# Kernel tuning notes

Hardware: AMD Instinct MI355X
Metric: run time of the kernel (lower is better)

Reference implementation:

```python
import math
import jax, jax.numpy as jnp
from jax import lax
import numpy as np

D_MODEL = 1024
BATCH = 16
SEQ = 2048
DEPTH = 2

CTX_LEN = 256
GRID_W = 64
EPS = 1e-6

MLSTM_HEADS = 4
MLSTM_HEAD_DIM = D_MODEL // 8
MLSTM_WIDTH = MLSTM_HEADS * MLSTM_HEAD_DIM
MLSTM_CHUNK = 128
FORGET_BIAS = 4.0
SGU_GROUPS = 4
SGU_WIDTH = D_MODEL // 4
SGU_CHUNK = 128
CONV_WIDTH = D_MODEL // 4
CONV_K = 31

MIX_WIDTH = MLSTM_WIDTH + SGU_WIDTH + CONV_WIDTH
FFN_HIDDEN = int(math.ceil(8 * D_MODEL / 3 / 256)) * 256

Q_OFF = 0
K_OFF = MLSTM_WIDTH
V_OFF = 2 * MLSTM_WIDTH
O_OFF = 3 * MLSTM_WIDTH
GATE_OFF = 4 * MLSTM_WIDTH
SGU_OFF = GATE_OFF + 4 * MLSTM_HEADS
CONV_OFF = SGU_OFF + 2 * SGU_WIDTH
IN_COLS = CONV_OFF + 2 * CONV_WIDTH


def rmsnorm(t, g):
    t32 = t.astype(jnp.float32)
    y = t32 * lax.rsqrt(jnp.mean(t32 * t32, axis=-1, keepdims=True) + EPS)
    return (y * g).astype(t.dtype)


def layernorm(t, g, b):
    t32 = t.astype(jnp.float32)
    mu = jnp.mean(t32, axis=-1, keepdims=True)
    d = t32 - mu
    var = jnp.mean(d * d, axis=-1, keepdims=True)
    return (d * lax.rsqrt(var + EPS) * g + b).astype(t.dtype)


def swiglu(h, w_gu, w_down):
    gate, up = jnp.split(h @ w_gu, 2, axis=-1)
    return (jax.nn.silu(gate) * up) @ w_down


def mlstm_inputs(p):
    B, L, _ = p.shape
    def heads(t):
        return t.reshape(B, L, MLSTM_HEADS, MLSTM_HEAD_DIM).transpose(0, 2, 1, 3).astype(jnp.float32)
    q = heads(p[..., Q_OFF:K_OFF])
    k = heads(p[..., K_OFF:V_OFF]) * (MLSTM_HEAD_DIM ** -0.5)
    v = heads(p[..., V_OFF:O_OFF])
    g = p[..., GATE_OFF:SGU_OFF].astype(jnp.float32).reshape(B, L, 4, MLSTM_HEADS).transpose(2, 0, 3, 1)
    gates = (g[0], jax.nn.log_sigmoid(g[1]), g[2], jax.nn.log_sigmoid(g[3]))
    return q, k, v, gates


def zero_state(batch):
    return (jnp.zeros((batch, MLSTM_HEADS, MLSTM_HEAD_DIM, MLSTM_HEAD_DIM), jnp.float32),
            jnp.zeros((batch, MLSTM_HEADS, MLSTM_HEAD_DIM), jnp.float32),
            jnp.zeros((batch, MLSTM_HEADS), jnp.float32))


def mlstm_scan(q, k, v, logi, logf, state, with_output):
    B, H, L, d = q.shape
    nc = L // MLSTM_CHUNK
    def to_chunks(t):
        t = t.reshape((B, H, nc, MLSTM_CHUNK) + t.shape[3:])
        return jnp.moveaxis(t, 2, 0)
    xs = tuple(to_chunks(t) for t in (q, k, v, logi, logf))
    order = jnp.tril(jnp.ones((MLSTM_CHUNK, MLSTM_CHUNK), bool))

    def step(carry, inp):
        C, n, m = carry
        qc, kc, vc, ic, fc = inp
        b = jnp.cumsum(fc, axis=-1)
        b_last = b[..., -1]
        w_log = b_last[..., None] - b + ic
        m_new = jnp.maximum(b_last + m, jnp.max(w_log, axis=-1))
        decay = jnp.exp(b_last + m - m_new)
        ks = kc * jnp.exp(w_log - m_new[..., None])[..., None]
        C_new = decay[..., None, None] * C + jnp.einsum('bhsk,bhsv->bhkv', ks, vc)
        n_new = decay[..., None] * n + jnp.sum(ks, axis=2)
        if not with_output:
            return (C_new, n_new, m_new), None
        a = b + m[..., None]
        Dlog = b[..., :, None] - b[..., None, :] + ic[..., None, :]
        Dlog = jnp.where(order, Dlog, -jnp.inf)
        m_t = jnp.maximum(a, jnp.max(Dlog, axis=-1))
        w_inter = jnp.exp(a - m_t)
        s = jnp.einsum('bhtk,bhsk->bhts', qc, kc) * jnp.exp(Dlog - m_t[..., None])
        num = w_inter[..., None] * jnp.einsum('bhtk,bhkv->bhtv', qc, C) + jnp.einsum('bhts,bhsv->bhtv', s, vc)
        den = w_inter * jnp.einsum('bhtk,bhk->bht', qc, n) + jnp.sum(s, axis=-1)
        h = num / jnp.maximum(jnp.abs(den), jnp.exp(-m_t))[..., None]
        return (C_new, n_new, m_new), h

    state, hs = lax.scan(step, state, xs)
    if not with_output:
        return None, state
    h = jnp.moveaxis(hs, 0, 2).reshape(B, H, L, d)
    return h, state


def _flip(t):
    return jnp.flip(t, axis=2)


def mlstm_bidir(q, k, v, gates, init_f, init_b, with_output):
    logi_f, logf_f, logi_b, logf_b = gates
    h_f, st_f = mlstm_scan(q, k, v, logi_f, logf_f, init_f, with_output)
    h_b, st_b = mlstm_scan(_flip(q), _flip(k), _flip(v), _flip(logi_b), _flip(logf_b), init_b, with_output)
    h = h_f + _flip(h_b) if with_output else None
    return h, st_f, st_b


def mlstm_post(h, o_pre, g):
    B, H, L, d = h.shape
    h = h * lax.rsqrt(jnp.mean(h * h, axis=-1, keepdims=True) + EPS)
    h = h.transpose(0, 2, 1, 3).reshape(B, L, H * d) * g
    return (h * jax.nn.sigmoid(o_pre.astype(jnp.float32))).astype(o_pre.dtype)


def chunk_sgu(z, ln_g, ln_b, w_s, b_s):
    z = jax.nn.gelu(z)
    u, v = jnp.split(z, 2, axis=-1)
    v = layernorm(v, ln_g, ln_b)
    B, L, C = v.shape
    vg = v.reshape(B, L // SGU_CHUNK, SGU_CHUNK, SGU_GROUPS, C // SGU_GROUPS)
    mixed = jnp.einsum('gpq,bnqgc->bnpgc', w_s, vg) + b_s.T[:, :, None]
    return u * mixed.reshape(B, L, C)


def dwconv1d(y, w, b):
    kw, ch = w.shape
    out = lax.conv_general_dilated(y, w.reshape(kw, 1, ch).astype(y.dtype), window_strides=(1,),
                                   padding=[(kw // 2, kw // 2)], dimension_numbers=('NWC', 'WIO', 'NWC'),
                                   feature_group_count=ch)
    return out + b


def axial_dwconv(y, w, b):
    B, L, C = y.shape
    rows = L // GRID_W
    half = C // 2
    yr = dwconv1d(y[..., :half].reshape(B * rows, GRID_W, half), w[:, :half], b[:half]).reshape(B, L, half)
    yc = y[..., half:].reshape(B, rows, GRID_W, half).transpose(0, 2, 1, 3).reshape(B * GRID_W, rows, half)
    yc = dwconv1d(yc, w[:, half:], b[half:]).reshape(B, GRID_W, rows, half).transpose(0, 2, 1, 3).reshape(B, L, half)
    return jnp.concatenate([yr, yc], axis=-1)


def conformer_conv(z, w_dw, b_dw, ln_g, ln_b, grid):
    a, g = jnp.split(z, 2, axis=-1)
    y = a * jax.nn.sigmoid(g)
    y = axial_dwconv(y, w_dw, b_dw) if grid else dwconv1d(y, w_dw, b_dw)
    return jax.nn.silu(layernorm(y, ln_g, ln_b))


def mix_groups(p, h_mlstm, mlstm_g, sgu_ln_g, sgu_ln_b, sgu_w, sgu_b, conv_w, conv_b, conv_ln_g, conv_ln_b, grid):
    y_a = mlstm_post(h_mlstm, p[..., O_OFF:GATE_OFF], mlstm_g)
    y_b = chunk_sgu(p[..., SGU_OFF:CONV_OFF], sgu_ln_g, sgu_ln_b, sgu_w, sgu_b)
    y_c = conformer_conv(p[..., CONV_OFF:IN_COLS], conv_w, conv_b, conv_ln_g, conv_ln_b, grid)
    return jnp.concatenate([y_a, y_b, y_c], axis=-1)


def setup_inputs(seed: int = 0) -> dict:
    key = jax.random.key(seed)
    ks = jax.random.split(key, 24)
    def nrm(k, shape, scale):
        return jax.random.normal(k, shape, jnp.float32) * scale
    fb = np.zeros((IN_COLS,), np.float32)
    fb[GATE_OFF + MLSTM_HEADS:GATE_OFF + 2 * MLSTM_HEADS] = FORGET_BIAS
    fb[GATE_OFF + 3 * MLSTM_HEADS:GATE_OFF + 4 * MLSTM_HEADS] = FORGET_BIAS
    return {
        'x': nrm(ks[0], (BATCH, SEQ, D_MODEL), 1.0),
        'c': nrm(ks[1], (BATCH, D_MODEL), 1.0),
        'ctx': nrm(ks[2], (BATCH, CTX_LEN, D_MODEL), 1.0),
        'c_ctx': nrm(ks[3], (D_MODEL,), 1.0),
        'w_mod': nrm(ks[4], (DEPTH, D_MODEL, 6 * D_MODEL), 0.5 * D_MODEL ** -0.5),
        'b_mod': nrm(ks[5], (DEPTH, 6 * D_MODEL), 0.02),
        'norm1_g': 1.0 + nrm(ks[6], (DEPTH, D_MODEL), 0.02),
        'w_in': nrm(ks[7], (DEPTH, D_MODEL, IN_COLS), D_MODEL ** -0.5),
        'b_in': nrm(ks[8], (DEPTH, IN_COLS), 0.02) + jnp.asarray(fb),
        'mlstm_g': 1.0 + nrm(ks[9], (DEPTH, MLSTM_WIDTH), 0.02),
        'sgu_ln_g': 1.0 + nrm(ks[10], (DEPTH, SGU_WIDTH), 0.02),
        'sgu_ln_b': nrm(ks[11], (DEPTH, SGU_WIDTH), 0.02),
        'sgu_w': nrm(ks[12], (DEPTH, SGU_GROUPS, SGU_CHUNK, SGU_CHUNK), SGU_CHUNK ** -0.5),
        'sgu_b': nrm(ks[13], (DEPTH, SGU_GROUPS, SGU_CHUNK), 0.02),
        'conv_w': nrm(ks[14], (DEPTH, CONV_K, CONV_WIDTH), CONV_K ** -0.5),
        'conv_b': nrm(ks[15], (DEPTH, CONV_WIDTH), 0.02),
        'conv_ln_g': 1.0 + nrm(ks[16], (DEPTH, CONV_WIDTH), 0.02),
        'conv_ln_b': nrm(ks[17], (DEPTH, CONV_WIDTH), 0.02),
        'w_out': nrm(ks[18], (DEPTH, MIX_WIDTH, D_MODEL), MIX_WIDTH ** -0.5),
        'norm2_g': 1.0 + nrm(ks[19], (DEPTH, D_MODEL), 0.02),
        'w_gu': nrm(ks[20], (DEPTH, D_MODEL, 2 * FFN_HIDDEN), D_MODEL ** -0.5),
        'w_down': nrm(ks[21], (DEPTH, FFN_HIDDEN, D_MODEL), FFN_HIDDEN ** -0.5),
        'final_g': 1.0 + nrm(ks[22], (D_MODEL,), 0.02),
    }


def reference(x, c, ctx, c_ctx, w_mod, b_mod, norm1_g, w_in, b_in, mlstm_g, sgu_ln_g, sgu_ln_b, sgu_w, sgu_b,
              conv_w, conv_b, conv_ln_g, conv_ln_b, w_out, norm2_g, w_gu, w_down, final_g):
    batch = x.shape[0]
    c_act = jax.nn.silu(c)
    cc_act = jax.nn.silu(c_ctx)
    xc = ctx
    for l in range(DEPTH):
        last = l == DEPTH - 1
        mod = (c_act @ w_mod[l] + b_mod[l])[:, None, :]
        modc = cc_act @ w_mod[l] + b_mod[l]
        sh1, sc1, g1, sh2, sc2, g2 = jnp.split(mod, 6, axis=-1)
        shc1, scc1, gc1, shc2, scc2, gc2 = jnp.split(modc, 6, axis=-1)

        px = (rmsnorm(x, norm1_g[l]) * (1.0 + sc1) + sh1) @ w_in[l] + b_in[l]
        pc = (rmsnorm(xc, norm1_g[l]) * (1.0 + scc1) + shc1) @ w_in[l] + b_in[l]
        qx, kx, vx, gtx = mlstm_inputs(px)
        qc, kc, vc, gtc = mlstm_inputs(pc)
        zs = zero_state(batch)
        h_c, st_f, st_b = mlstm_bidir(qc, kc, vc, gtc, zs, zs, not last)
        h_x, _, _ = mlstm_bidir(qx, kx, vx, gtx, st_f, st_b, True)

        y_x = mix_groups(px, h_x, mlstm_g[l], sgu_ln_g[l], sgu_ln_b[l], sgu_w[l], sgu_b[l],
                         conv_w[l], conv_b[l], conv_ln_g[l], conv_ln_b[l], True)
        x = x + g1 * (y_x @ w_out[l])
        x = x + g2 * swiglu(rmsnorm(x, norm2_g[l]) * (1.0 + sc2) + sh2, w_gu[l], w_down[l])

        if not last:
            y_c = mix_groups(pc, h_c, mlstm_g[l], sgu_ln_g[l], sgu_ln_b[l], sgu_w[l], sgu_b[l],
                             conv_w[l], conv_b[l], conv_ln_g[l], conv_ln_b[l], False)
            xc = xc + gc1 * (y_c @ w_out[l])
            xc = xc + gc2 * swiglu(rmsnorm(xc, norm2_g[l]) * (1.0 + scc2) + shc2, w_gu[l], w_down[l])
    return rmsnorm(x, final_g)
```

## Files before the change

kernel.hip:

```cpp
#include <hip/hip_runtime.h>
#include <cstdio>
#include <cstdint>
#ifndef MK_ONE_LAUNCH
#define MK_ONE_LAUNCH 1
#endif
namespace pg8 {
#define PG8_LAS __attribute__((address_space(3)))
typedef unsigned short bf16_t;
typedef short bf16x8 __attribute__((ext_vector_type(8)));
typedef float f32x4 __attribute__((ext_vector_type(4)));
typedef unsigned u32x4 __attribute__((ext_vector_type(4)));
constexpr int BM = 256, BK = 64, HALF = 128, HTB = HALF * BK * 2  , STAGE_BYTES = 8 * HTB, NXCD = 8, WGM = 4;

__host__ __device__ __forceinline__ int lds_byte(int r, int c) { const int st = (r >> 4) * 2 + (c >> 5), rr = r & 15, cc = c & 31, ob = rr * 64 + cc * 2; return st * 1024 + (ob ^ (((ob >> 9) & 1) << 5)); }
__host__ __device__ __forceinline__ void stage_rc(int b, int& R, int& C) { const int st = b / 1024, sb = b % 1024, swz = sb ^ (((sb >> 9) & 1) << 5); R = (st >> 1) * 16 + swz / 64; C = (st & 1) * 32 + (swz % 64) / 2; }
__host__ __device__ __forceinline__ int perm32(int rho) { const int n = rho >> 4, i = rho & 15; return 8 * (i >> 2) + 4 * n + (i & 3); }

struct Unit { int pm, pn; };
struct Gemm { const bf16_t* A; const bf16_t* Bt; int M, N, K; };

struct StaticOrder {
    int nM, nN, nwg, G, c;
    __host__ __device__ void init(int M, int N, int G_, int c_) { nM = M / BM; nN = N / BM; nwg = nM * nN; G = G_; c = c_; }
    __host__ __device__ bool next(int i, Unit& u) const {
// ... 338 lines not shown
    if ((++_sp & 255u) == 0u) { if (xb_ld(&(bar)[XB_TMO])) break; if (_sp > XB_SPIN_CAP) { atomicAdd(&(bar)[XB_TMO], 1u); break; } } } } while (0)

struct XcdBarrier {
    unsigned* bar; unsigned x;
    volatile LAS unsigned* st;
};

__device__ __forceinline__ XcdBarrier xcd_barrier_post(unsigned* bar, volatile LAS unsigned* st) {
    XcdBarrier b; b.bar = bar; b.x = xb_xcc_id(); b.st = st;
    if (threadIdx.x == 0) (void)xb_add(&bar[XB_XCNT(b.x)], 1u);
    return b;
}
__device__ __forceinline__ void xcd_barrier_complete(unsigned* bar, unsigned x, unsigned& nloc, unsigned& nx) {
    const unsigned G = gridDim.x * gridDim.y * gridDim.z;
    unsigned sum, cnt, mine, sp = 0u;
    for (;;) {
        sum = 0u; cnt = 0u; mine = 0u;
#pragma unroll
        for (unsigned j = 0; j < 16; ++j) { const unsigned c = xb_ld(&bar[XB_XCNT(j)]); sum += c; cnt += (c > 0u) ? 1u : 0u; mine = (j == x) ? c : mine; }
        if (sum == G) break;
        __builtin_amdgcn_s_sleep(1);
        if ((++sp & 255u) == 0u) { if (xb_ld(&bar[XB_TMO])) break; if (sp > XB_SPIN_CAP) { atomicAdd(&bar[XB_TMO], 1u); break; } }
    }
    nloc = mine > 0u ? mine : 1u; nx = cnt > 0u ? cnt : 1u;
}

__device__ __forceinline__ void xcd_barrier(const XcdBarrier& b) {
    asm volatile("s_waitcnt vmcnt(0)" ::: "memory");
    __syncthreads();
    if (threadIdx.x == 0) {
        unsigned* bar = b.bar;
        __builtin_amdgcn_s_waitcnt(0);
        unsigned nloc = b.st[0], nx = b.st[1];
        if (nloc == 0u) { xcd_barrier_complete(bar, b.x, nloc, nx); b.st[0] = nloc; b.st[1] = nx; }
        const unsigned old = xb_add(&bar[XB_XSUB(b.x)], 1u);
        const unsigned gen = old / nloc;
        if (old + 1u == (gen + 1u) * nloc) {
            __builtin_amdgcn_fence(__ATOMIC_RELEASE, "agent");
            asm volatile("s_waitcnt vmcnt(0)" ::: "memory");
            const unsigned og = xb_add(&bar[XB_TOP], 1u);
            const unsigned tg = og / nx;
            if (og + 1u == (tg + 1u) * nx) xb_add(&bar[XB_TOPGEN], 1u);
            else XB_SPIN(xb_ld(&bar[XB_TOPGEN]) == tg, bar);
            __builtin_amdgcn_fence(__ATOMIC_ACQUIRE, "agent");
            xb_add(&bar[XB_XGEN(b.x)], 1u);
            asm volatile("s_waitcnt vmcnt(0)" ::: "memory");
        } else {
            XB_SPIN(xb_ld(&bar[XB_XGEN(b.x)]) == gen, bar);
            __builtin_amdgcn_fence(__ATOMIC_ACQUIRE, "agent");
            asm volatile("s_waitcnt vmcnt(0)" ::: "memory");
        }
    }
    __syncthreads();
}

struct Args { const float* in[23]; float* out; unsigned char* ws; int ph_lo, ph_hi; };
enum { I_X = 0, I_C, I_CTX, I_CCTX, I_WMOD, I_BMOD, I_N1G, I_WIN, I_BIN, I_MG, I_SLG, I_SLB, I_SW, I_SB, I_CW, I_CB, I_CLG, I_CLB, I_WOUT, I_N2G, I_WGU, I_WDOWN, I_FG };

__device__ __forceinline__ int win_src_col(int n) {
    if (n < 2048) return n;
    if (n < 2560) return n + 16;
    if (n < 3072) { const int j = n - 2560, tile = j >> 8, jj = j & 255; return 2576 + (jj >> 7) * 256 + tile * 128 + (jj & 127); }
    if (n < 3088) return 2048 + (n - 3072);
    return -1;
}
__device__ __forceinline__ int wgu_src_col(int n) { const int tile = n >> 8, jj = n & 255; return (jj >> 7) * FF + tile * 128 + (jj & 127); }

__device__ __forceinline__ void transpose_item(const float* W, int K, int Nsrc, bf16* WT, int n0, int srcc0, int nvalid, int k0, LAS float* scr, int lane) {
    const int c4 = (lane & 7) * 4, r8 = lane >> 3;
    f32x4 v[8];
#pragma unroll
    for (int i = 0; i < 8; ++i) { v[i] = (f32x4){0.f, 0.f, 0.f, 0.f}; if (srcc0 >= 0 && c4 < nvalid) v[i] = *(const f32x4*)(W + (size_t)(k0 + 8 * i + r8) * Nsrc + srcc0 + c4); }
#pragma unroll
    for (int i = 0; i < 8; ++i) { LAS float* d = scr + (8 * i + r8) * 33 + c4; d[0] = v[i].x; d[1] = v[i].y; d[2] = v[i].z; d[3] = v[i].w; }
    LDS_WAIT(); asm volatile("" ::: "memory");
    const int c8 = lane & 7;
#pragma unroll
    for (int j = 0; j < 4; ++j) { const int n = (lane >> 3) + 8 * j; const LAS float* s = scr + (8 * c8) * 33 + n;
        v4u o; o.x = pk2(s[0 * 33], s[1 * 33]); o.y = pk2(s[2 * 33], s[3 * 33]); o.z = pk2(s[4 * 33], s[5 * 33]); o.w = pk2(s[6 * 33], s[7 * 33]);
        *(v4u*)(WT + (size_t)(n0 + n) * K + k0 + 8 * c8) = o; }
    LDS_WAIT(); asm volatile("" ::: "memory");
}

__device__ __forceinline__ void gemv17_cols(const LAS float* SL, LAS float* RED, const float* W, int N, int j0, int tid) {
    const int lane = tid & 63, wave = __builtin_amdgcn_readfirstlane(tid >> 6);
    const int j = j0 + lane; const bool ok = j < N;
    float acc[17];
#pragma unroll
    for (int r = 0; r < 17; ++r) acc[r] = 0.f;
    const float* wp = W + (size_t)(wave * 128) * N + (ok ? j : 0);
    const LAS float* sp = SL + wave * 128 * 20;
#pragma unroll 1
    for (int k0 = 0; k0 < 128; k0 += 16) {
    float wv[16];
#pragma unroll
    for (int kk = 0; kk < 16; ++kk) wv[kk] = ok ? wp[(size_t)(k0 + kk) * N] : 0.f;
#pragma unroll
    for (int kk = 0; kk < 16; ++kk) { const int k = k0 + kk; const float w = wv[kk];
        const LAS f32x4* s4 = (const LAS f32x4*)(sp + k * 20);
        const f32x4 a = s4[0], b = s4[1], c = s4[2], d = s4[3]; const float e = sp[k * 20 + 16];
        acc[0] += a.x * w; acc[1] += a.y * w; acc[2] += a.z * w; acc[3] += a.w * w; acc[4] += b.x * w; acc[5] += b.y * w; acc[6] += b.z * w; acc[7] += b.w * w;
        acc[8] += c.x * w; acc[9] += c.y * w; acc[10] += c.z * w; acc[11] += c.w * w; acc[12] += d.x * w; acc[13] += d.y * w; acc[14] += d.z * w; acc[15] += d.w * w; acc[16] += e * w; }
    }
#pragma unroll
    for (int r = 0; r < 17; ++r) RED[(wave * 17 + r) * 64 + lane] = acc[r];
}
__device__ __forceinline__ float gemv17_sum(const LAS float* RED, int e) {
    float s = 0.f;
#pragma unroll
    for (int w = 0; w < 8; ++w) s += RED[w * 17 * 64 + e];
    return s;
}

__device__ __forceinline__ void phase_prologue(const Args& a, LAS unsigned char* lds, int G, int tid, int lane, int wave) {
    unsigned char* ws = a.ws;
    LAS float* scr = (LAS float*)(lds + wave * 16384);
    const int gw = blockIdx.x * NWAVES + wave, NGW = G * NWAVES;
    constexpr int I_IN = 16 * (NIN / 32), I_OUT = 16 * 32, I_GU = 16 * (NGU / 32), I_DN = (FF / 64) * 32, I_LAYER = I_IN + I_OUT + I_GU + I_DN;
    for (int it = gw; it < 2 * I_LAYER; it += NGW) {
        const int l = it / I_LAYER; int r = it % I_LAYER;
        unsigned char* wl = ws + WS_W + (size_t)l * W_LAYER;
        if (r < I_IN) { const int kb = r / (NIN / 32), nb = r % (NIN / 32), n0 = nb * 32, sc = win_src_col(n0);
            transpose_item(a.in[I_WIN] + (size_t)l * D * NIN_O, D, NIN_O, (bf16*)(wl + WO_IN), n0, sc, n0 == 3072 ? 16 : 32, kb * 64, scr, lane); continue; }
        r -= I_IN;
        if (r < I_OUT) { const int kb = r / 32, nb = r % 32;
            transpose_item(a.in[I_WOUT] + (size_t)l * D * D, D, D, (bf16*)(wl + WO_OUT), nb * 32, nb * 32, 32, kb * 64, scr, lane); continue; }
        r -= I_OUT;
        if (r < I_GU) { const int kb = r / (NGU / 32), nb = r % (NGU / 32), n0 = nb * 32;
            transpose_item(a.in[I_WGU] + (size_t)l * D * NGU, D, NGU, (bf16*)(wl + WO_GU), n0, wgu_src_col(n0), 32, kb * 64, scr, lane); continue; }
        r -= I_GU;
        { const int kb = r / 32, nb = r % 32;
            transpose_item(a.in[I_WDOWN] + (size_t)l * FF * D, FF, D, (bf16*)(wl + WO_DOWN), nb * 32, nb * 32, 32, kb * 64, scr, lane); }
    }
    for (int e = blockIdx.x * NTHREADS + tid; e < 2 * NIN; e += G * NTHREADS) { const int l = e / NIN, n = e % NIN, s = win_src_col(n);
        ((float*)(ws + WS_BIN))[e] = s >= 0 ? a.in[I_BIN][l * NIN_O + s] : 0.f; }
    for (int e = blockIdx.x * NTHREADS + tid; e < 2 * 4 * 128 * 128; e += G * NTHREADS) ((bf16*)(ws + WS_SWB))[e] = (bf16)f2bf(a.in[I_SW][e]);
    __syncthreads();
    LAS float* SL = (LAS float*)lds; LAS float* RED = SL + 1024 * 20;
    float* MOD = (float*)(ws + WS_MOD);
    bool filled = false;
    for (int it = blockIdx.x; it < 2 * 96; it += G) {
        const int l = it / 96, j0 = (it % 96) * 64;
        if (!filled) { for (int e = tid; e < 17 * 1024; e += NTHREADS) { const int r = e >> 10, k = e & 1023; const float cv = r < 16 ? a.in[I_C][r * D + k] : a.in[I_CCTX][k]; SL[k * 20 + r] = cv * fsigmoid(cv); } filled = true; }
        __syncthreads();
        gemv17_cols(SL, RED, a.in[I_WMOD] + (size_t)l * D * MODW, MODW, j0, tid);
        __syncthreads();
        for (int e = tid; e < 17 * 64; e += NTHREADS) { const int r = e >> 6, j = j0 + (e & 63); MOD[(size_t)(l * 17 + r) * MODW + j] = gemv17_sum(RED, e) + a.in[I_BMOD][l * MODW + j]; }
    }
    __syncthreads();
}

__device__ __forceinline__ int wgu_dst_col(int c) { const int half = c >= FF ? 1 : 0, cc = c - half * FF; return (cc >> 7) * 256 + half * 128 + (cc & 127); }
__device__ __forceinline__ int win_dst_col(int c) {
    if (c < 2048) return c;
    if (c < 2064) return 3072 + (c - 2048);
    if (c < 2576) return c - 16;
    const int cc = c - 2576, half = cc >> 8, w = cc & 255; return 2560 + (w >> 7) * 256 + half * 128 + (w & 127);
}
__device__ __forceinline__ void phase_shifts(const Args& a, LAS unsigned char* lds, int G, int tid) {
    unsigned char* ws = a.ws; const float* MOD = (const float*)(ws + WS_MOD);
    for (int e = blockIdx.x * NTHREADS + tid; e < 2 * 2 * 17 * 1024; e += G * NTHREADS) { const int l = e / (2 * 17 * 1024), w = (e / (17 * 1024)) & 1, r = (e >> 10) % 17, c = e & 1023;
        ((float*)(ws + WS_GS))[e] = (w ? a.in[I_N2G] : a.in[I_N1G])[l * D + c] * (1.0f + MOD[(size_t)(l * 17 + r) * MODW + (w ? 4 : 1) * D + c]); }
    LAS float* SL = (LAS float*)lds; LAS float* RED = SL + 1024 * 20;
    for (int it = blockIdx.x; it < 176 + 49; it += G) {
        const bool gu = it < 176; const int l = gu ? it / 88 : 1, j0 = gu ? (it % 88) * 64 : (it - 176) * 64;
        const int shoff = gu ? 3 * D : 0, Nsrc = gu ? NGU : NIN_O;
        __syncthreads();
        for (int e = tid; e < 17 * 1024; e += NTHREADS) { const int r = e >> 10, k = e & 1023; SL[k * 20 + r] = MOD[(size_t)(l * 17 + r) * MODW + shoff + k]; }
        __syncthreads();
        gemv17_cols(SL, RED, gu ? a.in[I_WGU] + (size_t)l * D * NGU : a.in[I_WIN] + (size_t)D * NIN_O, Nsrc, j0, tid);
        __syncthreads();
        for (int e = tid; e < 17 * 64; e += NTHREADS) { const int r = e >> 6, j = j0 + (e & 63);
            if (j < Nsrc) { const float v = gemv17_sum(RED, e);
                if (gu) ((float*)(ws + WS_SHGU))[(size_t)(l * 17 + r) * NGU + wgu_dst_col(j)] = v;
                else ((float*)(ws + WS_SHIN))[(size_t)r * NIN + win_dst_col(j)] = v + a.in[I_BIN][NIN_O + j]; } }
    }
    __syncthreads();
}

__device__ __forceinline__ void phase_norm(const float* xl, const float* xc, bf16* A, const float* g, const float* mod, int sh_off, int nrows, int G, int lane, int wave) {
    const int gw = blockIdx.x * NWAVES + wave, NGW = G * NWAVES;
    for (int r = gw; r < nrows; r += NGW) {
        const float* xr = r < ML ? xl + (size_t)r * D : xc + (size_t)(r - ML) * D;
        const float* mr = mod + (size_t)modrow_of(r) * MODW + sh_off;
        f32x4 v[4]; float s = 0.f;
#pragma unroll
        for (int j = 0; j < 4; ++j) { v[j] = ((const f32x4*)xr)[lane + 64 * j]; s += (v[j].x * v[j].x + v[j].y * v[j].y) + (v[j].z * v[j].z + v[j].w * v[j].w); }
        const float rstd = 1.0f / sqrtf(wave_sum(s) * (1.0f / D) + EPS);
        unsigned long long* o8 = (unsigned long long*)(A + (size_t)r * D) + lane;
#pragma unroll
        for (int j = 0; j < 4; ++j) { const int c = (lane + 64 * j) * 4;
            const f32x4 gg = *(const f32x4*)(g + c), sh = *(const f32x4*)(mr + c), sc = *(const f32x4*)(mr + D + c);
            const f32x4 y = v[j] * rstd * gg * (1.0f + sc) + sh;
            o8[64 * j] = (unsigned long long)pk2(y.x, y.y) | ((unsigned long long)pk2(y.z, y.w) << 32); }
    }
}

__device__ __forceinline__ void phase_final(float* x, const float* g, int G, int lane, int wave) {
    const int gw = blockIdx.x * NWAVES + wave, NGW = G * NWAVES;
    for (int r = gw; r < ML; r += NGW) {
        float* xr = x + (size_t)r * D;
        f32x4 v[4]; float s = 0.f;
#pragma unroll
        for (int j = 0; j < 4; ++j) { v[j] = ((const f32x4*)xr)[lane + 64 * j]; s += (v[j].x * v[j].x + v[j].y * v[j].y) + (v[j].z * v[j].z + v[j].w * v[j].w); }
        const float rstd = 1.0f / sqrtf(wave_sum(s) * (1.0f / D) + EPS);
#pragma unroll
        for (int j = 0; j < 4; ++j) { const f32x4 gg = ((const f32x4*)g)[lane + 64 * j]; ((f32x4*)xr)[lane + 64 * j] = v[j] * rstd * gg; }
    }
}

constexpr int TB = 16;
__device__ __forceinline__ void mlstm_scan_item(const bf16* Q, const bf16* K, const bf16* V, const float* GT, float* HS0, float* HS1, int item, bool ctx_out, LAS unsigned char* lds, int tid) {
    const int b = item >> 3, h = (item >> 1) & 3, dir = item & 1;
    const int dv = tid & 127, kq = tid >> 7;
    LAS float* kbuf = (LAS float*)lds;
    LAS float* vbuf = kbuf + TB * 128;
    LAS float* qbuf = vbuf + TB * 128;
    LAS float* ibuf = qbuf + TB * 128;
    LAS float* fbuf = ibuf + TB;
    LAS float* red = fbuf + TB;
    LAS float* redd = red + 2 * 4 * 128;
    float* HS = dir ? HS1 : HS0;
    float C[32], nn[32];
#pragma unroll
    for (int j = 0; j < 32; ++j) { C[j] = 0.f; nn[j] = 0.f; }
    float m = 0.f; int par = 0;
    for (int s0 = 0; s0 < CTXL + SEQ; s0 += TB) {
        const bool isctx = s0 < CTXL; const int len = isctx ? CTXL : SEQ, i0 = isctx ? s0 : s0 - CTXL;
        const int rbase = isctx ? ML + b * CTXL : b * SEQ;
        for (int e = tid; e < TB * 384; e += NTHREADS) { const int tok = e / 384, c = e % 384, which = c >> 7, d = c & 127;
            const int t = dir ? (len - 1 - (i0 + tok)) : (i0 + tok); const size_t off = (size_t)(rbase + t) * HW + h * 128 + d;
            const bf16* src = which == 0 ? K : which == 1 ? V : Q;
            (which == 0 ? kbuf : which == 1 ? vbuf : qbuf)[tok * 128 + d] = bf2f(src[off]); }
        if (tid < TB) { const int t = dir ? (len - 1 - (i0 + tid)) : (i0 + tid); const float* gp = GT + (size_t)(rbase + t) * 16 + dir * 8 + h;
            const float iv = gp[0], fv = gp[4];
            ibuf[tid] = iv; fbuf[tid] = fminf(fv, 0.f) - log1pf(__expf(-fabsf(fv))); }
        __syncthreads();
        const bool wr_out = !isctx || ctx_out;
        for (int tok = 0; tok < TB; ++tok) {
            const float it = ibuf[tok], lf = fbuf[tok];
            const float mn = fmaxf(lf + m, it), aa = __expf(lf + m - mn), bc = __expf(it - mn); m = mn;
            const float vv = vbuf[tok * 128 + dv] * bc;
            float part = 0.f, dpart = 0.f;
            const LAS float* kp = kbuf + tok * 128 + kq * 32; const LAS float* qp = qbuf + tok * 128 + kq * 32;
#pragma unroll
            for (int j = 0; j < 32; ++j) { const float kk = kp[j], qq = qp[j];
                C[j] = aa * C[j] + kk * vv; part += C[j] * qq;
                nn[j] = aa * nn[j] + bc * kk; dpart += nn[j] * qq; }
            red[(par * 4 + kq) * 128 + dv] = part; if (dv == 0) redd[par * 4 + kq] = dpart;
            __syncthreads();
            if (tid < 128 && wr_out) {
                const float num = (red[(par * 4 + 0) * 128 + tid] + red[(par * 4 + 1) * 128 + tid]) + (red[(par * 4 + 2) * 128 + tid] + red[(par * 4 + 3) * 128 + tid]);
                const float den = (redd[par * 4 + 0] + redd[par * 4 + 1]) + (redd[par * 4 + 2] + redd[par * 4 + 3]);
// ... 493 lines not shown
        const int r = 4 * r4 + tq;
        f32x4 x[4];
#pragma unroll
        for (int c = 0; c < 4; ++c) x[c] = *(const f32x4*)(CV + (size_t)r * 256 + l16 * 16 + 4 * c);
        float s = 0.f;
#pragma unroll
        for (int c = 0; c < 4; ++c) s += (x[c].x + x[c].y) + (x[c].z + x[c].w);
        ROW_SUM16(s);
        const float mu = s * (1.0f / 256.0f); float vs = 0.f;
#pragma unroll
        for (int c = 0; c < 4; ++c) { x[c] = x[c] - mu; vs += (x[c].x * x[c].x + x[c].y * x[c].y) + (x[c].z * x[c].z + x[c].w * x[c].w); }
        ROW_SUM16(vs);
        const float rs = 1.0f / sqrtf(vs * (1.0f / 256.0f) + EPS);
        unsigned o[8];
#pragma unroll
        for (int c = 0; c < 4; ++c) { f32x4 y = x[c] * rs * gg[c] + bb[c];
            y.x *= fsigmoid(y.x); y.y *= fsigmoid(y.y); y.z *= fsigmoid(y.z); y.w *= fsigmoid(y.w);
            o[2 * c] = cvtpk(y.x, y.y); o[2 * c + 1] = cvtpk(y.z, y.w); }
        bf16* yp = Y + (size_t)r * D + 768 + l16 * 16;
        *(v4u*)yp = (v4u){o[0], o[1], o[2], o[3]}; *(v4u*)(yp + 8) = (v4u){o[4], o[5], o[6], o[7]};
    }
}
constexpr int N_PHASES = 18;
#ifndef MK_ONE_LAUNCH
#define MK_ONE_LAUNCH 0
#endif
#ifndef PH_MASK
#define PH_MASK 0x3ff
#endif
#ifndef REP_MASK
#define REP_MASK 0
#endif
#ifndef DEFER
#define DEFER 1
#endif
#ifndef SUBREP
#define SUBREP 0
#endif
#define SUBREPS(b) ((((SUBREP) >> (b)) & 1) + 1)
#define PH_EN(b) (((PH_MASK) >> (b)) & 1)

__global__ void __launch_bounds__(NTHREADS, 2) fwd_kernel(Args args) {
    extern __shared__ __attribute__((aligned(16))) unsigned char lds_raw[];
    LAS unsigned char* lds = (LAS unsigned char*)lds_raw;
    const int G = gridDim.x;
    unsigned char* ws = args.ws;
    volatile LAS unsigned* MISC = (volatile LAS unsigned*)(lds + MISC_OFF);
    for (int u = threadIdx.x; u < (LDS_BYTES - RING_BYTES) / 4; u += NTHREADS) ((LAS unsigned*)(lds + RING_BYTES))[u] = 0u;
    __syncthreads();
    XcdBarrier bar; bar.bar = (unsigned*)(ws + WS_CTL) + 4096; bar.x = 0; bar.st = nullptr;
    const int lo = args.ph_lo, hi = args.ph_hi;
    if (hi - lo > 1) bar = xcd_barrier_post((unsigned*)(ws + WS_CTL) + 4096, MISC + 8);
#define IN(k) (lo <= (k) && (k) < hi)
#define SEAM(k) do { if (IN(k) && IN((k) + 1)) xcd_barrier(bar); } while (0)

#pragma unroll 1
    for (int ph = lo; ph < hi; ++ph) {
#if REP_MASK
#pragma unroll 1
      for (int rep = 0; rep < ((ph >= 1 && ph <= 16 && (((REP_MASK) >> ((ph - 1) & 7)) & 1)) ? 2 : 1); ++rep) {
#else
      {
#endif
        int tid = threadIdx.x; asm volatile("" : "+v"(tid));
        const int lane = tid & 63, wave = __builtin_amdgcn_readfirstlane(tid >> 6);
        if (ph == 0) { if (PH_EN(8)) phase_prologue(args, lds, G, tid, lane, wave); }
        else if (ph == N_PHASES - 1) { if (PH_EN(9)) phase_final(args.out, args.in[I_FG], G, lane, wave); }
        else {
            const int l = (ph - 1) >> 3, k = (ph - 1) & 7;
            if (DEFER && (k == 5 || (k == 0 && l == 1))) continue;
            {
            const bool last = (l == DEPTH - 1);
            const int mrest = last ? ML : MT;
            const float* modl = (const float*)(ws + WS_MOD) + (size_t)l * 17 * MODW;
            const unsigned char* wl = ws + WS_W + (size_t)l * W_LAYER;
            if (k == 0 && PH_EN(0)) {
                phase_norm(l == 0 ? args.in[I_X] : args.out, l == 0 ? args.in[I_CTX] : (const float*)(ws + WS_XC), (bf16*)(ws + WS_A), args.in[I_N1G] + l * D, modl, 0, MT, G, lane, wave);
                if (DEFER) phase_shifts(args, lds, G, tid);
            } else if (k == 1 && PH_EN(1)) {
                int tk1 = tid; asm volatile("" : "+v"(tk1));
                pg8::Gemm g{(const bf16*)(ws + WS_A), (const bf16*)(wl + WO_IN), MT, NIN, D}; pg8::InLastOrder S; S.init(last, G, (int)blockIdx.x);
                pg8::EpiIn E{ws + WS_P, (!DEFER || l == 0) ? (const float*)(ws + WS_BIN) + l * NIN : (const float*)(ws + WS_SHIN), (!DEFER || l == 0) ? 0 : NIN, (!DEFER || l == 0) ? nullptr : (const float*)(ws + WS_SS) + 2 * MT};
                pg8::gemm_phase<pg8::EpiIn, pg8::InLastOrder, true, true>(lds, g, S, E, tk1);
            } else if (k == 2 && PH_EN(2)) {
                for (int rp = 0; rp < SUBREPS(0); ++rp)
                for (int it = blockIdx.x; it < 256; it += G)
                    mlstm_state_item((const bf16*)(ws + WS_K), (const bf16*)(ws + WS_V), (const float*)(ws + WS_GT), (bf16*)(ws + WS_CT), (float*)(ws + WS_NS), (float*)(ws + WS_TAB), it, !last, lds, tid);
                const int nch = mrest / 128;
                for (int rp = 0; rp < SUBREPS(1); ++rp)
                for (int it = blockIdx.x; it < nch; it += G)
                    sgu_item_mfma((const bf16*)(ws + WS_Z), args.in[I_SLG] + l * 256, args.in[I_SLB] + l * 256, (const bf16*)(ws + WS_SWB) + (size_t)l * 4 * 128 * 128, args.in[I_SB] + l * 4 * 128, (bf16*)(ws + WS_Y), it, lds, tid);
                { int tid2 = tid; asm volatile("" : "+v"(tid2)); const int lane2 = tid2 & 63, wave2 = __builtin_amdgcn_readfirstlane(tid2 >> 6);
                  const int ncv = last ? 2048 : 2304;
#pragma unroll 1
                  for (int rp = 0; rp < SUBREPS(2); ++rp)
#pragma unroll 1
                  for (int it = (int)((blockIdx.x + G / 2) % G) * NWAVES + wave2; it < ncv; it += G * NWAVES)
                      conv_wave_item((const bf16*)(ws + WS_YC), args.in[I_CW] + l * 31 * 256, args.in[I_CB] + l * 256, (float*)(ws + WS_CV), it, lane2); }
            } else if (k == 3 && PH_EN(3)) {
                for (int rp = 0; rp < SUBREPS(3); ++rp)
                mlstm_out_phase((const bf16*)(ws + WS_Q), (const bf16*)(ws + WS_K), (const bf16*)(ws + WS_V), (const bf16*)(ws + WS_OG), (const bf16*)(ws + WS_CT), (const float*)(ws + WS_NS), (const float*)(ws + WS_TAB),
                                args.in[I_MG] + l * HW, (bf16*)(ws + WS_Y), last ? 2 : 0, G, lds, tid);
                for (int rp = 0; rp < SUBREPS(4); ++rp)
                conv_finalize((const float*)(ws + WS_CV), args.in[I_CLG] + l * 256, args.in[I_CLB] + l * 256, (bf16*)(ws + WS_Y), mrest, G, tid);
            } else if (k == 4 && PH_EN(4)) {
                int tk2 = tid; asm volatile("" : "+v"(tk2));
                pg8::Gemm g{(const bf16*)(ws + WS_Y), (const bf16*)(wl + WO_OUT), mrest, D, D}; pg8::StaticOrder S; S.init(mrest, D, G, (int)blockIdx.x);
                pg8::EpiRes<DEFER != 0> E{l == 0 ? args.in[I_X] : args.out, args.out, l == 0 ? args.in[I_CTX] : (const float*)(ws + WS_XC), (float*)(ws + WS_XC), modl + 2 * D, ML,
                              (bf16*)(ws + WS_A), (const float*)(ws + WS_GS) + (size_t)((l * 2 + 1) * 17) * 1024, (float*)(ws + WS_SS) + (size_t)l * MT, lds + MX_OFF};
                pg8::gemm_phase<pg8::EpiRes<DEFER != 0>, pg8::StaticOrder, true, true>(lds, g, S, E, tk2);
            } else if (k == 5 && PH_EN(5)) {
                phase_norm(args.out, (const float*)(ws + WS_XC), (bf16*)(ws + WS_A), args.in[I_N2G] + l * D, modl, 3 * D, mrest, G, lane, wave);
            } else if (k == 6 && PH_EN(6)) {
                int tk3 = tid; asm volatile("" : "+v"(tk3));
                pg8::Gemm g{(const bf16*)(ws + WS_A), (const bf16*)(wl + WO_GU), mrest, NGU, D}; pg8::StaticOrder S; S.init(mrest, NGU, G, (int)blockIdx.x);
                pg8::EpiGU E{(bf16*)(ws + WS_H), DEFER ? (const float*)(ws + WS_SS) + (size_t)l * MT : nullptr, DEFER ? (const float*)(ws + WS_SHGU) + (size_t)l * 17 * NGU : nullptr};
                pg8::gemm_phase<pg8::EpiGU, pg8::StaticOrder, true, true>(lds, g, S, E, tk3);
            } else if (PH_EN(7)) {
                int tk4 = tid; asm volatile("" : "+v"(tk4));
                pg8::Gemm g{(const bf16*)(ws + WS_H), (const bf16*)(wl + WO_DOWN), mrest, D, FF}; pg8::StaticOrder S; S.init(mrest, D, G, (int)blockIdx.x);
                pg8::EpiRes<DEFER != 0> E{args.out, args.out, (const float*)(ws + WS_XC), (float*)(ws + WS_XC), modl + 5 * D, ML,
                              (bf16*)(ws + WS_A), (const float*)(ws + WS_GS) + (size_t)(2 * 17) * 1024, (float*)(ws + WS_SS) + 2 * (size_t)MT, lds + MX_OFF};
                pg8::gemm_phase<pg8::EpiRes<DEFER != 0>, pg8::StaticOrder, true, true>(lds, g, S, E, tk4);
            }
            }
        }
      }
        if (ph + 1 < hi) xcd_barrier(bar);
    }
#undef IN
#undef SEAM
}

extern "C" void kernel_launch(void* const* d_in, const int* in_sizes, int n_in, void* d_out, int out_size, void* d_ws, size_t ws_size, hipStream_t stream) {
    static int grid = 0;
    if (grid == 0) {
        if (n_in != 23 || in_sizes[0] != ML * D || out_size != ML * D || ws_size < WS_END) {
            fprintf(stderr, "kernel_launch: unexpected problem (n_in %d, in0 %d, out %d, ws %zu < %zu); nothing launched\n", n_in, n_in > 0 ? in_sizes[0] : -1, out_size, ws_size, (size_t)WS_END); grid = -1; return; }
        int dev = 0, cus = 0, per_cu = 0;
        if (hipGetDevice(&dev) != hipSuccess || hipDeviceGetAttribute(&cus, hipDeviceAttributeMultiprocessorCount, dev) != hipSuccess) { grid = -1; return; }
        if (hipFuncSetAttribute((const void*)fwd_kernel, hipFuncAttributeMaxDynamicSharedMemorySize, LDS_BYTES) != hipSuccess) { fprintf(stderr, "kernel_launch: hipFuncSetAttribute failed\n"); grid = -1; return; }
        if (hipOccupancyMaxActiveBlocksPerMultiprocessor(&per_cu, (const void*)fwd_kernel, NTHREADS, LDS_BYTES) != hipSuccess || per_cu < 1) {
            fprintf(stderr, "kernel_launch: occupancy query reports %d blocks per CU\n", per_cu); per_cu = 1; }
        (void)hipGetLastError();
        grid = cus;
    }
    if (grid < 0) return;
    if (hipMemsetAsync((char*)d_ws + WS_CTL, 0, ZERO_BYTES, stream) != hipSuccess) { fprintf(stderr, "kernel_launch: memset failed\n"); return; }
    Args a{};
    for (int i = 0; i < 23; ++i) a.in[i] = (const float*)d_in[i];
    a.out = (float*)d_out; a.ws = (unsigned char*)d_ws;
#if MK_ONE_LAUNCH
    a.ph_lo = 0; a.ph_hi = N_PHASES;
    hipLaunchKernelGGL(fwd_kernel, dim3(grid), dim3(NTHREADS), LDS_BYTES, stream, a);
#else
    for (int p = 0; p < N_PHASES; ++p) { a.ph_lo = p; a.ph_hi = p + 1; hipLaunchKernelGGL(fwd_kernel, dim3(grid), dim3(NTHREADS), LDS_BYTES, stream, a); }
#endif
    const hipError_t le = hipPeekAtLastError();
    if (le != hipSuccess) fprintf(stderr, "kernel_launch: launch failed: %s\n", hipGetErrorName(le));
}
```

Measured before the change: 2.468 ms.

## Defer weight transposes into idle blocks of later GEMM phases

```diff
diff --git a/kernel.hip b/kernel.hip
--- a/kernel.hip
+++ b/kernel.hip
@@ -444,6 +444,7 @@
     LDS_WAIT(); asm volatile("" ::: "memory");
 }
 
+template <int NB>
 __device__ __forceinline__ void gemv17_cols(const LAS float* SL, LAS float* RED, const float* W, int N, int j0, int tid) {
     const int lane = tid & 63, wave = __builtin_amdgcn_readfirstlane(tid >> 6);
     const int j = j0 + lane; const bool ok = j < N;
@@ -453,12 +454,12 @@
     const float* wp = W + (size_t)(wave * 128) * N + (ok ? j : 0);
     const LAS float* sp = SL + wave * 128 * 20;
 #pragma unroll 1
-    for (int k0 = 0; k0 < 128; k0 += 16) {
-    float wv[16];
-#pragma unroll
-    for (int kk = 0; kk < 16; ++kk) wv[kk] = ok ? wp[(size_t)(k0 + kk) * N] : 0.f;
-#pragma unroll
-    for (int kk = 0; kk < 16; ++kk) { const int k = k0 + kk; const float w = wv[kk];
+    for (int k0 = 0; k0 < 128; k0 += NB) {
+    float wv[NB];
+#pragma unroll
+    for (int kk = 0; kk < NB; ++kk) wv[kk] = ok ? wp[(size_t)(k0 + kk) * N] : 0.f;
+#pragma unroll
+    for (int kk = 0; kk < NB; ++kk) { const int k = k0 + kk; const float w = wv[kk];
         const LAS f32x4* s4 = (const LAS f32x4*)(sp + k * 20);
         const f32x4 a = s4[0], b = s4[1], c = s4[2], d = s4[3]; const float e = sp[k * 20 + 16];
         acc[0] += a.x * w; acc[1] += a.y * w; acc[2] += a.z * w; acc[3] += a.w * w; acc[4] += b.x * w; acc[5] += b.y * w; acc[6] += b.z * w; acc[7] += b.w * w;
@@ -474,38 +475,44 @@
     return s;
 }
 
+constexpr int TI_IN = 16 * (NIN / 32), TI_OUT = 16 * 32, TI_GU = 16 * (NGU / 32), TI_DN = (FF / 64) * 32, TI_LAYER = TI_IN + TI_OUT + TI_GU + TI_DN;
+__device__ __forceinline__ void transpose_range(const Args& a, LAS unsigned char* lds, int first, int count, int wi, int nw, int lane, int wave) {
+    unsigned char* ws = a.ws;
+    LAS float* scr = (LAS float*)(lds + wave * 16384);
+    for (int it = first + wi; it < first + count; it += nw) {
+        const int l = it / TI_LAYER; int r = it % TI_LAYER;
+        unsigned char* wl = ws + WS_W + (size_t)l * W_LAYER;
+        if (r < TI_IN) { const int kb = r / (NIN / 32), nb = r % (NIN / 32), n0 = nb * 32, sc = win_src_col(n0);
+            transpose_item(a.in[I_WIN] + (size_t)l * D * NIN_O, D, NIN_O, (bf16*)(wl + WO_IN), n0, sc, n0 == 3072 ? 16 : 32, kb * 64, scr, lane); continue; }
+        r -= TI_IN;
+        if (r < TI_OUT) { const int kb = r / 32, nb = r % 32;
+            transpose_item(a.in[I_WOUT] + (size_t)l * D * D, D, D, (bf16*)(wl + WO_OUT), nb * 32, nb * 32, 32, kb * 64, scr, lane); continue; }
+        r -= TI_OUT;
+        if (r < TI_GU) { const int kb = r / (NGU / 32), nb = r % (NGU / 32), n0 = nb * 32;
+            transpose_item(a.in[I_WGU] + (size_t)l * D * NGU, D, NGU, (bf16*)(wl + WO_GU), n0, wgu_src_col(n0), 32, kb * 64, scr, lane); continue; }
+        r -= TI_GU;
+        { const int kb = r / 32, nb = r % 32;
+            transpose_item(a.in[I_WDOWN] + (size_t)l * FF * D, FF, D, (bf16*)(wl + WO_DOWN), nb * 32, nb * 32, 32, kb * 64, scr, lane); }
+    }
+}
 __device__ __forceinline__ void phase_prologue(const Args& a, LAS unsigned char* lds, int G, int tid, int lane, int wave) {
     unsigned char* ws = a.ws;
-    LAS float* scr = (LAS float*)(lds + wave * 16384);
-    const int gw = blockIdx.x * NWAVES + wave, NGW = G * NWAVES;
-    constexpr int I_IN = 16 * (NIN / 32), I_OUT = 16 * 32, I_GU = 16 * (NGU / 32), I_DN = (FF / 64) * 32, I_LAYER = I_IN + I_OUT + I_GU + I_DN;
-    for (int it = gw; it < 2 * I_LAYER; it += NGW) {
-        const int l = it / I_LAYER; int r = it % I_LAYER;
-        unsigned char* wl = ws + WS_W + (size_t)l * W_LAYER;
-        if (r < I_IN) { const int kb = r / (NIN / 32), nb = r % (NIN / 32), n0 = nb * 32, sc = win_src_col(n0);
-            transpose_item(a.in[I_WIN] + (size_t)l * D * NIN_O, D, NIN_O, (bf16*)(wl + WO_IN), n0, sc, n0 == 3072 ? 16 : 32, kb * 64, scr, lane); continue; }
-        r -= I_IN;
-        if (r < I_OUT) { const int kb = r / 32, nb = r % 32;
-            transpose_item(a.in[I_WOUT] + (size_t)l * D * D, D, D, (bf16*)(wl + WO_OUT), nb * 32, nb * 32, 32, kb * 64, scr, lane); continue; }
-        r -= I_OUT;
-        if (r < I_GU) { const int kb = r / (NGU / 32), nb = r % (NGU / 32), n0 = nb * 32;
-            transpose_item(a.in[I_WGU] + (size_t)l * D * NGU, D, NGU, (bf16*)(wl + WO_GU), n0, wgu_src_col(n0), 32, kb * 64, scr, lane); continue; }
-        r -= I_GU;
-        { const int kb = r / 32, nb = r % 32;
-            transpose_item(a.in[I_WDOWN] + (size_t)l * FF * D, FF, D, (bf16*)(wl + WO_DOWN), nb * 32, nb * 32, 32, kb * 64, scr, lane); }
-    }
+    transpose_range(a, lds, 0, G == 256 ? TI_IN : 2 * TI_LAYER, blockIdx.x * NWAVES + wave, G * NWAVES, lane, wave);
     for (int e = blockIdx.x * NTHREADS + tid; e < 2 * NIN; e += G * NTHREADS) { const int l = e / NIN, n = e % NIN, s = win_src_col(n);
         ((float*)(ws + WS_BIN))[e] = s >= 0 ? a.in[I_BIN][l * NIN_O + s] : 0.f; }
     for (int e = blockIdx.x * NTHREADS + tid; e < 2 * 4 * 128 * 128; e += G * NTHREADS) ((bf16*)(ws + WS_SWB))[e] = (bf16)f2bf(a.in[I_SW][e]);
     __syncthreads();
+    asm volatile("" : "+v"(tid));
     LAS float* SL = (LAS float*)lds; LAS float* RED = SL + 1024 * 20;
     float* MOD = (float*)(ws + WS_MOD);
     bool filled = false;
     for (int it = blockIdx.x; it < 2 * 96; it += G) {
         const int l = it / 96, j0 = (it % 96) * 64;
-        if (!filled) { for (int e = tid; e < 17 * 1024; e += NTHREADS) { const int r = e >> 10, k = e & 1023; const float cv = r < 16 ? a.in[I_C][r * D + k] : a.in[I_CCTX][k]; SL[k * 20 + r] = cv * fsigmoid(cv); } filled = true; }
+        if (!filled) {
+#pragma unroll 2
+            for (int e = tid; e < 17 * 1024; e += NTHREADS) { const int r = e >> 10, k = e & 1023; const float cv = r < 16 ? a.in[I_C][r * D + k] : a.in[I_CCTX][k]; SL[k * 20 + r] = cv * fsigmoid(cv); } filled = true; }
         __syncthreads();
-        gemv17_cols(SL, RED, a.in[I_WMOD] + (size_t)l * D * MODW, MODW, j0, tid);
+        gemv17_cols<16>(SL, RED, a.in[I_WMOD] + (size_t)l * D * MODW, MODW, j0, tid);
         __syncthreads();
         for (int e = tid; e < 17 * 64; e += NTHREADS) { const int r = e >> 6, j = j0 + (e & 63); MOD[(size_t)(l * 17 + r) * MODW + j] = gemv17_sum(RED, e) + a.in[I_BMOD][l * MODW + j]; }
     }
@@ -528,9 +535,10 @@
         const bool gu = it < 176; const int l = gu ? it / 88 : 1, j0 = gu ? (it % 88) * 64 : (it - 176) * 64;
         const int shoff = gu ? 3 * D : 0, Nsrc = gu ? NGU : NIN_O;
         __syncthreads();
+#pragma unroll 4
         for (int e = tid; e < 17 * 1024; e += NTHREADS) { const int r = e >> 10, k = e & 1023; SL[k * 20 + r] = MOD[(size_t)(l * 17 + r) * MODW + shoff + k]; }
         __syncthreads();
-        gemv17_cols(SL, RED, gu ? a.in[I_WGU] + (size_t)l * D * NGU : a.in[I_WIN] + (size_t)D * NIN_O, Nsrc, j0, tid);
+        gemv17_cols<16>(SL, RED, gu ? a.in[I_WGU] + (size_t)l * D * NGU : a.in[I_WIN] + (size_t)D * NIN_O, Nsrc, j0, tid);
         __syncthreads();
         for (int e = tid; e < 17 * 64; e += NTHREADS) { const int r = e >> 6, j = j0 + (e & 63);
             if (j < Nsrc) { const float v = gemv17_sum(RED, e);
@@ -1190,6 +1198,8 @@
                 pg8::Gemm g{(const bf16*)(ws + WS_A), (const bf16*)(wl + WO_IN), MT, NIN, D}; pg8::InLastOrder S; S.init(last, G, (int)blockIdx.x);
                 pg8::EpiIn E{ws + WS_P, (!DEFER || l == 0) ? (const float*)(ws + WS_BIN) + l * NIN : (const float*)(ws + WS_SHIN), (!DEFER || l == 0) ? 0 : NIN, (!DEFER || l == 0) ? nullptr : (const float*)(ws + WS_SS) + 2 * MT};
                 pg8::gemm_phase<pg8::EpiIn, pg8::InLastOrder, true, true>(lds, g, S, E, tk1);
+                if (l == 0 && G == 256 && blockIdx.x >= 80)
+                    transpose_range(args, lds, TI_IN, TI_LAYER - TI_IN, (blockIdx.x - 80) * NWAVES + wave, 176 * NWAVES, lane, wave);
             } else if (k == 2 && PH_EN(2)) {
                 for (int rp = 0; rp < SUBREPS(0); ++rp)
                 for (int it = blockIdx.x; it < 256; it += G)
@@ -1217,6 +1227,8 @@
                 pg8::EpiRes<DEFER != 0> E{l == 0 ? args.in[I_X] : args.out, args.out, l == 0 ? args.in[I_CTX] : (const float*)(ws + WS_XC), (float*)(ws + WS_XC), modl + 2 * D, ML,
                               (bf16*)(ws + WS_A), (const float*)(ws + WS_GS) + (size_t)((l * 2 + 1) * 17) * 1024, (float*)(ws + WS_SS) + (size_t)l * MT, lds + MX_OFF};
                 pg8::gemm_phase<pg8::EpiRes<DEFER != 0>, pg8::StaticOrder, true, true>(lds, g, S, E, tk2);
+                if (l == 0 && G == 256 && blockIdx.x >= 64)
+                    transpose_range(args, lds, TI_LAYER, TI_LAYER, (blockIdx.x - 64) * NWAVES + wave, 192 * NWAVES, lane, wave);
             } else if (k == 5 && PH_EN(5)) {
                 phase_norm(args.out, (const float*)(ws + WS_XC), (bf16*)(ws + WS_A), args.in[I_N2G] + l * D, modl, 3 * D, mrest, G, lane, wave);
             } else if (k == 6 && PH_EN(6)) {
```

New measurement: 2.464 ms. About the same (-0.1%).
